# Kernel tuning notes

Measured on AMD Instinct MI355X. Metric: run time of the kernel, lower is better.

Reference implementation:

```python
import jax, jax.numpy as jnp
from jax import lax

D_MODEL = 2048
BATCH = 16
SEQ = 2048
DEPTH = 1
DEC_BATCH = 32
DEC_SEQ = 32
PAST_LEN = 4096

D_MIX = D_MODEL
D_ATTN = D_MIX // 2
D_LRU = D_MIX - D_ATTN
HEAD_DIM = 128
N_HEADS = D_ATTN // HEAD_DIM
N_LRU_BLOCKS = 8
LRU_BLOCK = D_LRU // N_LRU_BLOCKS
CONV_W = 4
LRU_C = 8.0
Q_BLOCK = 128
SPLITS = (D_ATTN, 2 * D_ATTN, 3 * D_ATTN, 3 * D_ATTN + N_HEADS,
          4 * D_ATTN + N_HEADS, 4 * D_ATTN + N_HEADS + D_LRU)
D_IN = 4 * D_ATTN + N_HEADS + 2 * D_LRU
ALPHA = (2.0 * DEPTH) ** 0.25
BETA = (8.0 * DEPTH) ** -0.25
LN_EPS = 1e-5
RMS_EPS = 1e-6


F32 = jnp.float32


def project(x, w_in, b_f):
    B, T, _ = x.shape
    z = jnp.einsum('btd,de->bte', x, w_in)
    o = SPLITS
    q = z[..., :o[0]].reshape(B, T, N_HEADS, HEAD_DIM)
    k = z[..., o[0]:o[1]].reshape(B, T, N_HEADS, HEAD_DIM)
    v = z[..., o[1]:o[2]].reshape(B, T, N_HEADS, HEAD_DIM)
    logf = jax.nn.log_sigmoid((z[..., o[2]:o[3]] + b_f).astype(F32))
    g_a = z[..., o[3]:o[4]]
    x_l = z[..., o[4]:o[5]]
    g_l = z[..., o[5]:]
    return q, k, v, logf, g_a, x_l, g_l


def fox_prompt(q, k, v, logf):
    B, S = q.shape[:2]
    scale = HEAD_DIM ** -0.5
    c = jnp.cumsum(logf, axis=1)
    cT = jnp.transpose(c, (0, 2, 1))
    nb = S // Q_BLOCK
    qb = jnp.transpose(q.reshape(B, nb, Q_BLOCK, N_HEADS, HEAD_DIM), (1, 0, 2, 3, 4))
    cb = jnp.transpose(c.reshape(B, nb, Q_BLOCK, N_HEADS), (1, 0, 3, 2))
    kpos = jnp.arange(S)

    def one_block(args):
        i, qi, ci = args
        s = jnp.einsum('bqhd,bkhd->bhqk', qi, k).astype(F32) * scale
        s = s + (ci[..., :, None] - cT[..., None, :])
        qpos = i * Q_BLOCK + jnp.arange(Q_BLOCK)
        mask = kpos[None, :] <= qpos[:, None]
        s = jnp.where(mask, s, -jnp.inf)
        p = jax.nn.softmax(s, axis=-1)
        return jnp.einsum('bhqk,bkhd->bqhd', p.astype(v.dtype), v)

    out = lax.map(one_block, (jnp.arange(nb), qb, cb))
    return jnp.transpose(out, (1, 0, 2, 3, 4)).reshape(B, S, N_HEADS, HEAD_DIM)


def fox_sample(q, k, v, logf, cache_k, cache_v, cache_logf):
    P = cache_k.shape[1]
    T = q.shape[1]
    scale = HEAD_DIM ** -0.5
    c_past = jnp.cumsum(cache_logf.astype(F32), axis=1)
    c_new = c_past[:, -1:, :] + jnp.cumsum(logf, axis=1)
    c_all = jnp.concatenate([c_past, c_new], axis=1)
    k_all = jnp.concatenate([cache_k, k.astype(cache_k.dtype)], axis=1)
    v_all = jnp.concatenate([cache_v, v.astype(cache_v.dtype)], axis=1)
    s = jnp.einsum('bqhd,bkhd->bhqk', q, k_all).astype(F32) * scale
    s = s + (jnp.transpose(c_new, (0, 2, 1))[..., :, None] - jnp.transpose(c_all, (0, 2, 1))[..., None, :])
    kpos = jnp.arange(P + T)
    qpos = P + jnp.arange(T)
    s = jnp.where(kpos[None, :] <= qpos[:, None], s, -jnp.inf)
    p = jax.nn.softmax(s, axis=-1)
    return jnp.einsum('bhqk,bkhd->bqhd', p.astype(v_all.dtype), v_all)


def rglru_branch(x_l, conv_hist, h0, reset_first, conv_w, conv_b, w_r, b_r, w_i, b_i, lru_lambda):
    B, T, _ = x_l.shape
    xpad = jnp.concatenate([conv_hist.astype(x_l.dtype), x_l], axis=1)
    xc = conv_b + xpad[:, 0:T] * conv_w[0]
    for j in range(1, CONV_W):
        xc = xc + xpad[:, j:j + T] * conv_w[j]
    new_hist = xpad[:, T:]
    xb = xc.reshape(B, T, N_LRU_BLOCKS, LRU_BLOCK)
    r = jax.nn.sigmoid((jnp.einsum('btnj,njk->btnk', xb, w_r).reshape(B, T, D_LRU) + b_r).astype(F32))
    i = jax.nn.sigmoid((jnp.einsum('btnj,njk->btnk', xb, w_i).reshape(B, T, D_LRU) + b_i).astype(F32))
    log_a = -LRU_C * r * jax.nn.softplus(-lru_lambda.astype(F32))
    a = jnp.exp(log_a)
    mult = jnp.sqrt(-jnp.expm1(2.0 * log_a))
    if reset_first:
        mult = jnp.where((jnp.arange(T) == 0)[None, :, None], 1.0, mult)
    u = mult * i * xc.astype(F32)

    def step(h, au):
        a_t, u_t = au
        h = a_t * h + u_t
        return h, h

    h_T, hs = lax.scan(step, h0.astype(F32), (jnp.swapaxes(a, 0, 1), jnp.swapaxes(u, 0, 1)))
    return jnp.swapaxes(hs, 0, 1).astype(x_l.dtype), h_T, new_hist


def group_rms(y, g, n_groups):
    B, T, D = y.shape
    yg = y.astype(F32).reshape(B, T, n_groups, D // n_groups)
    yg = yg * lax.rsqrt(jnp.mean(jnp.square(yg), axis=-1, keepdims=True) + RMS_EPS)
    return yg.reshape(B, T, D) * g.astype(F32)


def mix_and_norm(x, attn, lru, g_a, g_l, g_attn, g_lru, w_out, ln_g, ln_b):
    B, T, _ = x.shape
    ya = group_rms(attn.reshape(B, T, D_ATTN), g_attn, N_HEADS) * jax.nn.silu(g_a.astype(F32))
    yl = group_rms(lru, g_lru, N_LRU_BLOCKS) * jax.nn.silu(g_l.astype(F32))
    ycat = jnp.concatenate([ya, yl], axis=-1).astype(x.dtype)
    out = jnp.einsum('bte,ed->btd', ycat, w_out)
    h = ALPHA * x.astype(F32) + out.astype(F32)
    mu = jnp.mean(h, axis=-1, keepdims=True)
    var = jnp.mean(jnp.square(h - mu), axis=-1, keepdims=True)
    return ((h - mu) * lax.rsqrt(var + LN_EPS) * ln_g + ln_b).astype(x.dtype)


def setup_inputs(seed: int = 0) -> dict:
    key = jax.random.key(seed)
    ks = jax.random.split(key, 22)
    nrm = jax.random.normal
    x_prompt = nrm(ks[0], (BATCH, SEQ, D_MODEL), F32)
    x_sample = nrm(ks[1], (DEC_BATCH, DEC_SEQ, D_MODEL), F32)
    cache_k = nrm(ks[2], (DEPTH, DEC_BATCH, PAST_LEN, N_HEADS, HEAD_DIM), F32)
    cache_v = nrm(ks[3], (DEPTH, DEC_BATCH, PAST_LEN, N_HEADS, HEAD_DIM), F32)
    head_bias = jnp.linspace(2.0, 7.0, N_HEADS, dtype=F32)
    cache_logf = jax.nn.log_sigmoid(nrm(ks[4], (DEPTH, DEC_BATCH, PAST_LEN, N_HEADS), F32) + head_bias)
    state_h = 0.5 * nrm(ks[5], (DEPTH, DEC_BATCH, D_LRU), F32)
    state_conv = nrm(ks[6], (DEPTH, DEC_BATCH, CONV_W - 1, D_LRU), F32)
    w_in = nrm(ks[7], (DEPTH, D_MODEL, D_IN), F32) * D_MODEL ** -0.5
    b_f = head_bias + 0.1 * nrm(ks[8], (DEPTH, N_HEADS), F32)
    conv_w = nrm(ks[9], (DEPTH, CONV_W, D_LRU), F32) * CONV_W ** -0.5
    conv_b = 0.01 * nrm(ks[10], (DEPTH, D_LRU), F32)
    w_r = nrm(ks[11], (DEPTH, N_LRU_BLOCKS, LRU_BLOCK, LRU_BLOCK), F32) * LRU_BLOCK ** -0.5
    b_r = 0.01 * nrm(ks[12], (DEPTH, D_LRU), F32)
    w_i = nrm(ks[13], (DEPTH, N_LRU_BLOCKS, LRU_BLOCK, LRU_BLOCK), F32) * LRU_BLOCK ** -0.5
    b_i = 0.01 * nrm(ks[14], (DEPTH, D_LRU), F32)
    a_target = jax.random.uniform(ks[15], (DEPTH, D_LRU), F32, minval=0.9, maxval=0.999)
    p = a_target ** (1.0 / LRU_C)
    lru_lambda = jnp.log(p) - jnp.log1p(-p)
    g_attn = 1.0 + 0.02 * nrm(ks[16], (DEPTH, D_ATTN), F32)
    g_lru = 1.0 + 0.02 * nrm(ks[17], (DEPTH, D_LRU), F32)
    w_out = nrm(ks[18], (DEPTH, D_MIX, D_MODEL), F32) * (D_MIX ** -0.5) * BETA
    ln_g = 1.0 + 0.02 * nrm(ks[19], (DEPTH, D_MODEL), F32)
    ln_b = 0.01 * nrm(ks[20], (DEPTH, D_MODEL), F32)
    return {'x_prompt': x_prompt, 'x_sample': x_sample, 'cache_k': cache_k, 'cache_v': cache_v,
            'cache_logf': cache_logf, 'state_h': state_h, 'state_conv': state_conv,
            'w_in': w_in, 'b_f': b_f, 'conv_w': conv_w, 'conv_b': conv_b, 'w_r': w_r, 'b_r': b_r,
            'w_i': w_i, 'b_i': b_i, 'lru_lambda': lru_lambda, 'g_attn': g_attn, 'g_lru': g_lru,
            'w_out': w_out, 'ln_g': ln_g, 'ln_b': ln_b}


def reference(x_prompt, x_sample, cache_k, cache_v, cache_logf, state_h, state_conv,
              w_in, b_f, conv_w, conv_b, w_r, b_r, w_i, b_i, lru_lambda,
              g_attn, g_lru, w_out, ln_g, ln_b):
    xp, xs = x_prompt, x_sample
    kp_l, vp_l, fp_l, hp_l, cp_l = [], [], [], [], []
    ks_l, vs_l, fs_l, hs_l, cs_l = [], [], [], [], []
    for l in range(DEPTH):
        lru_w = (conv_w[l], conv_b[l], w_r[l], b_r[l], w_i[l], b_i[l], lru_lambda[l])
        q, k, v, logf, g_a, x_l, g_l = project(xp, w_in[l], b_f[l])
        attn = fox_prompt(q, k, v, logf)
        hist0 = jnp.zeros((xp.shape[0], CONV_W - 1, D_LRU), xp.dtype)
        h0 = jnp.zeros((xp.shape[0], D_LRU), F32)
        lru, h_T, hist_T = rglru_branch(x_l, hist0, h0, True, *lru_w)
        kp_l.append(k); vp_l.append(v); fp_l.append(logf); hp_l.append(h_T); cp_l.append(hist_T)
        xp = mix_and_norm(xp, attn, lru, g_a, g_l, g_attn[l], g_lru[l], w_out[l], ln_g[l], ln_b[l])
        q, k, v, logf, g_a, x_l, g_l = project(xs, w_in[l], b_f[l])
        attn = fox_sample(q, k, v, logf, cache_k[l], cache_v[l], cache_logf[l])
        lru, h_T, hist_T = rglru_branch(x_l, state_conv[l], state_h[l], False, *lru_w)
        ks_l.append(k); vs_l.append(v); fs_l.append(logf); hs_l.append(h_T); cs_l.append(hist_T)
        xs = mix_and_norm(xs, attn, lru, g_a, g_l, g_attn[l], g_lru[l], w_out[l], ln_g[l], ln_b[l])
    k_prompt = jnp.stack(kp_l, 0)
    v_prompt = jnp.stack(vp_l, 0)
    logf_prompt = jnp.stack(fp_l, 0)
    h_prompt = jnp.stack(hp_l, 0)
    conv_prompt = jnp.stack(cp_l, 0)
    k_sample = jnp.stack(ks_l, 0)
    v_sample = jnp.stack(vs_l, 0)
    logf_sample = jnp.stack(fs_l, 0)
    h_sample = jnp.stack(hs_l, 0)
    conv_sample = jnp.stack(cs_l, 0)
    return (xp, xs, k_prompt, v_prompt, logf_prompt, h_prompt, conv_prompt,
            k_sample, v_sample, logf_sample, h_sample, conv_sample)
```

## Files before the change

kernel.hip:

```cpp
#include <hip/hip_runtime.h>
#include <hip/hip_bf16.h>
#include <cstdio>
#include <cstdint>

#ifndef MK_N_LAUNCHES
#define MK_N_LAUNCHES 1
#endif

namespace pg8 {
#define PG8_LAS __attribute__((address_space(3)))
typedef unsigned short bf16_t;
typedef short bf16x8 __attribute__((ext_vector_type(8)));
typedef float f32x4 __attribute__((ext_vector_type(4)));
typedef unsigned u32x4 __attribute__((ext_vector_type(4)));
constexpr int BM = 256, BK = 64, HALF = 128, HTB = HALF * BK * 2  , STAGE_BYTES = 8 * HTB, NXCD = 8, WGM = 8;

__host__ __device__ __forceinline__ int lds_byte(int r, int c) { const int st = (r >> 4) * 2 + (c >> 5), rr = r & 15, cc = c & 31, ob = rr * 64 + cc * 2; return st * 1024 + (ob ^ (((ob >> 9) & 1) << 5)); }
__host__ __device__ __forceinline__ void stage_rc(int b, int& R, int& C) { const int st = b / 1024, sb = b % 1024, swz = sb ^ (((sb >> 9) & 1) << 5); R = (st >> 1) * 16 + swz / 64; C = (st & 1) * 32 + (swz % 64) / 2; }
__host__ __device__ __forceinline__ int perm32(int rho) { const int n = rho >> 4, i = rho & 15; return 8 * (i >> 2) + 4 * n + (i & 3); }

struct Unit { int pm, pn; };
struct Gemm { const bf16_t* A; const bf16_t* Bt; int M, N, K; };

struct StaticOrder {
    int nM, nN, nwg, G, c;
    __host__ __device__ void init(int M, int N, int G_, int c_) { nM = M / BM; nN = N / BM; nwg = nM * nN; G = G_; c = c_; }
    __host__ __device__ bool next(int i, Unit& u) const {
        const long L = (long)i * G + c; if (L >= nwg) return false;
        int wgid = (int)L; { const int q = nwg / NXCD, r = nwg % NXCD, xcd = wgid % NXCD, off = wgid / NXCD; wgid = (xcd < r ? xcd * (q + 1) : r * (q + 1) + (xcd - r) * q) + off; }
        const int nig = WGM * nN, gid = wgid / nig, fm = gid * WGM, gsz = (nM - fm) < WGM ? (nM - fm) : WGM;
        u.pm = fm + ((wgid % nig) % gsz); u.pn = (wgid % nig) / gsz; return true;
    }
    __device__ __forceinline__ void a_ready(const Unit&) const {}
    __device__ __forceinline__ void done(const Unit&) const {}
};

__device__ __forceinline__ unsigned cvt_pk_bf16(float lo, float hi) { unsigned r; asm volatile("v_cvt_pk_bf16_f32 %0, %1, %2" : "=v"(r) : "v"(lo), "v"(hi)); return r; }
__device__ __forceinline__ float silu_f(float v) { return v * __builtin_amdgcn_rcpf(1.0f + __builtin_amdgcn_exp2f(-1.4426950408889634f * v)); }

struct EpiIn {
    static constexpr bool PERM = true, AFTER_DRAIN = false;
    bf16_t* act; size_t act_stride;
    float* kout_p; float* vout_p; float* kout_s; float* vout_s; float* conv_p; float* conv_s;
    __device__ __forceinline__ void operator()(const f32x4 (&acc)[2][2][4][2], const Unit& u, int wr, int wc, int fr, int fq) const {
        const int ty = u.pn >> 2, colt = (u.pn & 3) * BM;
        const int row0 = u.pm * BM + wr * 64 + fr, col0 = colt + wc * 32 + 8 * fq;
        const bool samp = u.pm >= 128; const int rofs = samp ? 32768 : 0;
        bf16_t* base = act + (size_t)ty * act_stride;
        float* fo = (ty == 1) ? (samp ? kout_s : kout_p) : ((ty == 2) ? (samp ? vout_s : vout_p) : nullptr);
        const bool do_silu = (ty == 3) || (ty == 5);
#pragma unroll
        for (int ai = 0; ai < 2; ++ai)
#pragma unroll
            for (int m = 0; m < 4; ++m) { const int row = row0 + ai * HALF + m * 16; bf16_t* rowp = base + (size_t)row * 1024 + col0;
#pragma unroll
                for (int bj = 0; bj < 2; ++bj) { f32x4 v0 = acc[ai][bj][m][0], v1 = acc[ai][bj][m][1];
                    if (fo) { float* fp = fo + (size_t)(row - rofs) * 1024 + col0 + bj * HALF; *(f32x4*)fp = v0; *(f32x4*)(fp + 4) = v1; }
                    if (ty == 4) {
                        const int rl = row - rofs; const int t = samp ? (rl & 31) : (rl & 2047); const int tl = samp ? 29 : 2045;
                        if (t >= tl) { float* cp = (samp ? conv_s + (size_t)((rl >> 5) * 3 + (t - tl)) * 1024 : conv_p + (size_t)((rl >> 11) * 3 + (t - tl)) * 1024) + col0 + bj * HALF;
                            *(f32x4*)cp = v0; *(f32x4*)(cp + 4) = v1; }
                    }
                    if (do_silu) { v0[0] = silu_f(v0[0]); v0[1] = silu_f(v0[1]); v0[2] = silu_f(v0[2]); v0[3] = silu_f(v0[3]); v1[0] = silu_f(v1[0]); v1[1] = silu_f(v1[1]); v1[2] = silu_f(v1[2]); v1[3] = silu_f(v1[3]); }
                    u32x4 w; w.x = cvt_pk_bf16(v0[0], v0[1]); w.y = cvt_pk_bf16(v0[2], v0[3]); w.z = cvt_pk_bf16(v1[0], v1[1]); w.w = cvt_pk_bf16(v1[2], v1[3]);
                    *(u32x4*)(rowp + bj * HALF) = w; } }
    }
};
struct EpiOut {
    static constexpr bool PERM = true, AFTER_DRAIN = false;
    bf16_t* O;
    __device__ __forceinline__ void operator()(const f32x4 (&acc)[2][2][4][2], const Unit& u, int wr, int wc, int fr, int fq) const {
        const int row0 = u.pm * BM + wr * 64 + fr, col0 = u.pn * BM + wc * 32 + 8 * fq;
#pragma unroll
        for (int ai = 0; ai < 2; ++ai)
#pragma unroll
            for (int m = 0; m < 4; ++m) { bf16_t* rowp = O + (size_t)(row0 + ai * HALF + m * 16) * 2048 + col0;
#pragma unroll
                for (int bj = 0; bj < 2; ++bj) { const f32x4 v0 = acc[ai][bj][m][0], v1 = acc[ai][bj][m][1];
                    u32x4 w; w.x = cvt_pk_bf16(v0[0], v0[1]); w.y = cvt_pk_bf16(v0[2], v0[3]); w.z = cvt_pk_bf16(v1[0], v1[1]); w.w = cvt_pk_bf16(v1[2], v1[3]);
                    *(u32x4*)(rowp + bj * HALF) = w; } }
    }
};

__device__ __forceinline__ void map_tiles(int L, int nM, int nN, Unit& u) {
    const int nwg = nM * nN; int wgid = L; { const int q = nwg / NXCD, r = nwg % NXCD, xcd = wgid % NXCD, off = wgid / NXCD; wgid = (xcd < r ? xcd * (q + 1) : r * (q + 1) + (xcd - r) * q) + off; }
    const int nig = WGM * nN, gid = wgid / nig, fm = gid * WGM, gsz = (nM - fm) < WGM ? (nM - fm) : WGM;
    u.pm = fm + ((wgid % nig) % gsz); u.pn = (wgid % nig) / gsz;
}
struct InMain {
    int G, c;
// ... 324 lines not shown
            for (int d0 = 0; d0 < 4; ++d0) { const float ga = __uint_as_float((unsigned)gq[r8][d0] << 16);
                const float v = o[d0][r] * rs[r] * gw[d0] * ga; const float vn = __shfl_xor(v, 1);
                if ((r32 & 1) == 0) *(unsigned*)(cur.Y + (size_t)orow * LDY + d0 * 32 + r32) = cvtpk(v, vn); } }
        asm volatile("" ::: "memory"); }
    __syncthreads();
#undef RESC
#undef KBASE
#undef MASKT
#undef SEAM_K0
#undef HALF_STEP
}
#undef ROW
#undef VMW
#undef VMWN
#undef SLOAD_H
#undef SWRITE_HK
#undef SWRITE_HV
#undef SWRITE_H

struct SwaItem { int bh, qb0, qb1; };
__device__ __forceinline__ SwaItem swa_decode(int L, int nbh, int nqb, int nx) {
    SwaItem it; int x;
    { const int xcd = L & 7, k = L >> 3, gi = k / nx, r = k - gi * nx; it.bh = gi * 8 + xcd; x = r; }
    it.qb0 = x; it.qb1 = nqb - 1 - x;
    return it;
}
struct PTensors { const bf16* Q; const bf16* K; const bf16* V; const float* Bias; const bf16* GA; bf16* Y; const float* gattn; };
__device__ __forceinline__ BlockRef swa_ref(const SwaItem& it, int pass, const PTensors& T) {
    const int qb = pass ? it.qb1 : it.qb0, b = it.bh >> 3, h = it.bh & 7; const size_t row0 = (size_t)b * 2048 + (size_t)qb * QB;
    BlockRef r; r.Q = T.Q + row0 * LDR + h * D; r.K = T.K + (size_t)b * 2048 * LDR + h * D; r.V = T.V + (size_t)b * 2048 * LDR + h * D;
    r.Bias = T.Bias + (size_t)it.bh * 2048; r.GA = T.GA + row0 * LDR + h * D; r.Y = T.Y + row0 * LDY + h * D; r.gattn = T.gattn + h * D; r.P0 = qb * QB;
    return r;
}
__device__ __forceinline__ void prompt_item(char* lds, const PTensors& T, int L) {
    constexpr int nqb = 8, nx = 4, nbh = 128;
    const SwaItem it = swa_decode(L, nbh, nqb, nx);
    const BlockRef b1 = swa_ref(it, 1, T);
    BlockRef cur = swa_ref(it, 0, T), nxt = b1;
    Seam S;
    causal_prime(cur, lds, S);
    int par = 0;
#pragma unroll 1
    for (int p = 0; p < 2; ++p) { causal_block(cur, nxt, lds, S, par); cur = b1; nxt = b1; par ^= 1; }
}
}

namespace sa {
using namespace pa;
constexpr int SA_BIAS = 131072, SA_WS = SA_BIAS + 4160 * 4, SA_M = SA_WS + 2048, SA_L = SA_M + 1024, SA_WT = SA_L + 1024, LDS_BYTES = SA_WT + 64;
constexpr float SQRTD = 11.313708498984761f, C2 = 1.4426950408889634f * SCALE;
struct STensors { const bf16* Q; const bf16* Kn; const bf16* Vn; const float* ck; const float* cv; const float* clogf; const float* logf_s; const bf16* GA; bf16* Y; const float* gattn; };

__device__ __forceinline__ void sm_step(f32x16& p, float& m_reg, float& l_reg, float& alpha, bf16x8& pa0, bf16x8& pa1) {
    float pmax = p[0];
#pragma unroll
    for (int r = 1; r < 16; ++r) pmax = fmaxf(pmax, p[r]);
    { auto rr = __builtin_amdgcn_permlane32_swap(__float_as_uint(pmax), __float_as_uint(pmax), false, false);
      pmax = fmaxf(__uint_as_float(rr[0]), __uint_as_float(rr[1])); }
    float mn;
    if (__builtin_expect(__all((pmax - m_reg) * SCALE <= THR), 1)) { mn = m_reg; alpha = 1.f; }
    else { mn = fmaxf(m_reg, pmax); alpha = __builtin_amdgcn_exp2f((m_reg - mn) * C2); m_reg = mn; }
    const float mnL = -mn * C2;
    float ps = 0.f;
#pragma unroll
    for (int r = 0; r < 16; ++r) { p[r] = __builtin_amdgcn_exp2f(fmaf(p[r], C2, mnL)); ps += p[r]; }
    { auto rr = __builtin_amdgcn_permlane32_swap(__float_as_uint(ps), __float_as_uint(ps), false, false);
      ps = __uint_as_float(rr[0]) + __uint_as_float(rr[1]); }
    l_reg = l_reg * alpha + ps;
#define PK4(P, B_, OUT) do { unsigned a0 = cvtpk(P[B_+0], P[B_+1]), a1 = cvtpk(P[B_+2], P[B_+3]);                          \
        unsigned b0 = cvtpk(P[B_+4], P[B_+5]), b1 = cvtpk(P[B_+6], P[B_+7]);                                             \
        auto r0 = __builtin_amdgcn_permlane32_swap(a0, b0, false, false); auto r1 = __builtin_amdgcn_permlane32_swap(a1, b1, false, false); \
        u32x4 w = {r0[0], r1[0], r0[1], r1[1]}; OUT = *reinterpret_cast<bf16x8*>(&w); } while (0)
    PK4(p, 0, pa0); PK4(p, 8, pa1);
#undef PK4
}

// ... 143 lines not shown
#pragma unroll
        for (int d0 = 0; d0 < 4; ++d0) gw[d0] = T.gattn[h * 128 + d0 * 32 + r32];
        const bf16* gap = T.GA + (size_t)b * 32 * 1024 + h * 128; bf16* yp = T.Y + (size_t)b * 32 * 2048 + h * 128;
        unsigned short gq[16][4];
#pragma unroll
        for (int r = 0; r < 16; ++r) { const int orow = crow(r, hi);
#pragma unroll
            for (int d0 = 0; d0 < 4; ++d0) gq[r][d0] = *(const unsigned short*)(gap + (size_t)orow * 1024 + d0 * 32 + r32); }
#pragma unroll
        for (int r = 0; r < 16; ++r) { const int orow = crow(r, hi);
#pragma unroll
            for (int d0 = 0; d0 < 4; ++d0) { const float ga = __uint_as_float((unsigned)gq[r][d0] << 16);
                const float v = o[d0][r] * rs[r] * gw[d0] * ga; const float vn = __shfl_xor(v, 1);
                if ((r32 & 1) == 0) *(unsigned*)(yp + (size_t)orow * 2048 + d0 * 32 + r32) = cvtpk(v, vn); } }
    }
    __syncthreads();
#undef SA_ISSUE
#undef SA_WRITE_K
#undef SA_WRITE_V
#undef SA_VMW
#undef SA_LGW
#undef SA_QKT
#undef SA_RESC
#undef SA_TRRD
#undef SA_PV
#undef SA_OWR
#undef SA_OAD
}
}

namespace lru {
using namespace pa;
constexpr int WP = 272;
constexpr int L_WR = 0, L_WI = 128 * WP, L_CW = 2 * 128 * WP, L_CST = L_CW + 5 * 128 * 4, L_XA = L_CST + 4 * 128 * 4, L_XU = L_XA + 2 * 8 * 32 * 4, L_CAR = L_XU + 2 * 8 * 32 * 4, LDS_BYTES = L_CAR + 2 * 128 * 4;
struct LTensors { const bf16* XL; const bf16* GL; bf16* Y; const bf16* WrT; const bf16* WiT; const float* conv_w; const float* conv_b; const float* b_r; const float* b_i; const float* lam; const float* g_lru;
                  const float* state_h; const float* state_conv; float* h_p; float* h_s; };

__device__ __forceinline__ void load_weights(char* lds, const LTensors& T, int n) {
    int tid = threadIdx.x; asm volatile("" : "+v"(tid));
#pragma unroll
    for (int i = 0; i < 4; ++i) { const int ch = tid + 512 * i, row = ch >> 4, c16 = ch & 15;
        *(u32x4*)(lds + L_WR + row * WP + c16 * 16) = *(const u32x4*)((const char*)(T.WrT + (size_t)n * 16384) + row * 256 + c16 * 16);
        *(u32x4*)(lds + L_WI + row * WP + c16 * 16) = *(const u32x4*)((const char*)(T.WiT + (size_t)n * 16384) + row * 256 + c16 * 16); }
    for (int i = tid; i < 5 * 128; i += 512) { const int d = i >> 7, c = i & 127; ((float*)(lds + L_CW))[i] = (d < 4) ? T.conv_w[d * 1024 + n * 128 + c] : T.conv_b[n * 128 + c]; }
    if (tid < 128) { const int c = n * 128 + tid; float* cst = (float*)(lds + L_CST);
        cst[tid] = T.b_r[c]; cst[128 + tid] = T.b_i[c]; const float lam = T.lam[c]; cst[256 + tid] = 8.0f * (fmaxf(-lam, 0.f) + log1pf(expf(-fabsf(lam)))); cst[384 + tid] = T.g_lru[c]; }
    if (tid < 256) ((float*)(lds + L_CAR))[tid] = 0.f;
}
template <bool SAMPLE>
__device__ __forceinline__ void tile_afrags(const char* lds, const bf16* xl, int t0, const float* hist, bf16x8 (&af)[8], int r32, int hi) {
    const float* cw = (const float*)(lds + L_CW);
#pragma unroll
    for (int kh = 0; kh < 2; ++kh) {
        bf16x8 raw[4][4];
#pragma unroll
        for (int k4 = 0; k4 < 4; ++k4)
#pragma unroll
            for (int d = 0; d < 4; ++d) { const int tt = r32 - 3 + d; raw[k4][d] = (bf16x8){0, 0, 0, 0, 0, 0, 0, 0};
                if (t0 + tt >= 0) raw[k4][d] = *(const bf16x8*)(xl + (ptrdiff_t)tt * 1024 + (kh * 4 + k4) * 16 + hi * 8); }
#pragma unroll
        for (int k4 = 0; k4 < 4; ++k4) { const int ks = kh * 4 + k4, c8 = ks * 16 + hi * 8;
            f32x4 x0 = *(const f32x4*)(cw + 4 * 128 + c8), x1 = *(const f32x4*)(cw + 4 * 128 + c8 + 4);
#pragma unroll
            for (int d = 0; d < 4; ++d) { const int tt = r32 - 3 + d; const bf16x8 rw = raw[k4][d];
                f32x4 v0 = (f32x4){__uint_as_float((unsigned)(unsigned short)rw[0] << 16), __uint_as_float((unsigned)(unsigned short)rw[1] << 16), __uint_as_float((unsigned)(unsigned short)rw[2] << 16), __uint_as_float((unsigned)(unsigned short)rw[3] << 16)};
                f32x4 v1 = (f32x4){__uint_as_float((unsigned)(unsigned short)rw[4] << 16), __uint_as_float((unsigned)(unsigned short)rw[5] << 16), __uint_as_float((unsigned)(unsigned short)rw[6] << 16), __uint_as_float((unsigned)(unsigned short)rw[7] << 16)};
                if (SAMPLE) { if (t0 + tt < 0) { const float* hp = hist + (size_t)(tt + 3) * 1024 + c8; v0 = *(const f32x4*)hp; v1 = *(const f32x4*)(hp + 4); } }
// ... 19 lines not shown
        f1.x = (c1 && (j >> 1) == 0) ? one : 0u; f1.y = (c1 && (j >> 1) == 1) ? one : 0u; f1.z = (c1 && (j >> 1) == 2) ? one : 0u; f1.w = (c1 && (j >> 1) == 3) ? one : 0u;
        ax = __builtin_amdgcn_mfma_f32_32x32x16_bf16(af[2 * cb], *reinterpret_cast<bf16x8*>(&f0), ax, 0, 0, 0);
        ax = __builtin_amdgcn_mfma_f32_32x32x16_bf16(af[2 * cb + 1], *reinterpret_cast<bf16x8*>(&f1), ax, 0, 0, 0); }
    const float* cst = (const float*)(lds + L_CST) + cb * 32 + r32;
    const float cbr = cst[0], cbi = cst[128], csp = cst[256];
    const bool first = first0 && (hi == 0);
#pragma unroll
    for (int r = 0; r < 16; ++r) {
        const float rg = __builtin_amdgcn_rcpf(1.0f + __builtin_amdgcn_exp2f(-1.4426950408889634f * (ar[r] + cbr)));
        const float ig = __builtin_amdgcn_rcpf(1.0f + __builtin_amdgcn_exp2f(-1.4426950408889634f * (ai[r] + cbi)));
        const float av = __builtin_amdgcn_exp2f(-1.4426950408889634f * csp * rg);
        float mult = __builtin_amdgcn_sqrtf(fmaxf(fmaf(-av, av, 1.0f), 0.f));
        if (r == 0 && first) mult = 1.0f;
        ar[r] = av; ai[r] = mult * ig * ax[r]; }
    float Ag[4], Ug[4];
#pragma unroll
    for (int gl = 0; gl < 4; ++gl) { const int r0 = 4 * gl;
        float pa = ar[r0], pu = ai[r0];
#pragma unroll
        for (int k = 1; k < 4; ++k) { pu = fmaf(ar[r0 + k], pu, ai[r0 + k]); pa = ar[r0 + k] * pa; ar[r0 + k] = pa; ai[r0 + k] = pu; }
        Ag[gl] = pa; Ug[gl] = pu; }
    float GA = 1.0f, GU = 0.f;
#pragma unroll
    for (int gl = 0; gl < 4; ++gl) { const int r0 = 4 * gl;
        const float oA = __shfl_xor(Ag[gl], 32), oU = __shfl_xor(Ug[gl], 32);
        const float sA0 = hi ? oA : Ag[gl], sU0 = hi ? oU : Ug[gl], sA1 = hi ? Ag[gl] : oA, sU1 = hi ? Ug[gl] : oU;
        const float GA1 = sA0 * GA, GU1 = fmaf(sA0, GU, sU0);
        const float mA = hi ? GA1 : GA, mU = hi ? GU1 : GU;
#pragma unroll
        for (int k = 0; k < 4; ++k) { PU[r0 + k] = fmaf(ar[r0 + k], mU, ai[r0 + k]); PA[r0 + k] = ar[r0 + k] * mA; }
        GA = sA1 * GA1; GU = fmaf(sA1, GU1, sU1); }
    tA = GA; tU = GU;
}
__device__ __forceinline__ void tile_out(const char* lds, f32x16 (&H)[4], const bf16* gl, bf16* y, int r32, int hi) {
    const float* cst = (const float*)(lds + L_CST) + 384 + r32;
    const float cg0 = cst[0], cg1 = cst[32], cg2 = cst[64], cg3 = cst[96];
#pragma unroll
    for (int rh = 0; rh < 2; ++rh) {
        unsigned short gq[8][4];
#pragma unroll
        for (int r8 = 0; r8 < 8; ++r8) { const int tt = crow(rh * 8 + r8, hi);
#pragma unroll
            for (int cb = 0; cb < 4; ++cb) gq[r8][cb] = *(const unsigned short*)(gl + (size_t)tt * 1024 + cb * 32 + r32); }
#pragma unroll
        for (int r8 = 0; r8 < 8; ++r8) { const int r = rh * 8 + r8; float s = 0.f;
#pragma unroll
            for (int cb = 0; cb < 4; ++cb) s = fmaf(H[cb][r], H[cb][r], s);
            s += __shfl_xor(s, 1); s += __shfl_xor(s, 2); s += __shfl_xor(s, 4); s += __shfl_xor(s, 8); s += __shfl_xor(s, 16);
            const float rs = __builtin_amdgcn_rsqf(s * (1.0f / 128.0f) + 1e-6f); const int tt = crow(r, hi);
#pragma unroll
            for (int cb = 0; cb < 4; ++cb) { const float g = __uint_as_float((unsigned)gq[r8][cb] << 16);
                const float v = H[cb][r] * rs * (cb == 0 ? cg0 : (cb == 1 ? cg1 : (cb == 2 ? cg2 : cg3))) * g; const float vn = __shfl_xor(v, 1);
                if ((r32 & 1) == 0) *(unsigned*)(y + (size_t)tt * 2048 + cb * 32 + r32) = cvtpk(v, vn); } }
        asm volatile("" ::: "memory"); }
}
__device__ __forceinline__ void prompt_unit(char* lds, const LTensors& T, int b, int n) {
    const int tid = threadIdx.x, wid = __builtin_amdgcn_readfirstlane(tid >> 6); const int lane0 = tid & 63;
    load_weights(lds, T, n);
    __syncthreads();
    float* XA = (float*)(lds + L_XA); float* XU = (float*)(lds + L_XU); float* CAR = (float*)(lds + L_CAR);
#pragma unroll 1
    for (int ch = 0; ch < 8; ++ch) {
        int lane = lane0; asm volatile("" : "+v"(lane)); const int r32 = lane & 31, hi = lane >> 5;
        const int t0 = ch * 256 + wid * 32; const size_t row = (size_t)b * 2048 + t0;
        bf16x8 af[8];
        tile_afrags<false>(lds, T.XL + row * 1024 + n * 128, t0, nullptr, af, r32, hi);
        f32x16 H[4];
#pragma unroll
        for (int cb = 0; cb < 4; ++cb) { const int par = cb & 1, c = cb * 32 + r32;
            f32x16 PA, PU; float tA, tU;
            cb_maps(lds, af, cb, t0 == 0, PA, PU, tA, tU, r32, hi);
            if (hi == 0) { XA[(par * 8 + wid) * 32 + r32] = tA; XU[(par * 8 + wid) * 32 + r32] = tU; }
            __syncthreads();
            float hin = CAR[(ch & 1) * 128 + c];
            for (int w2 = 0; w2 < wid; ++w2) hin = fmaf(XA[(par * 8 + w2) * 32 + r32], hin, XU[(par * 8 + w2) * 32 + r32]);
#pragma unroll
            for (int r = 0; r < 16; ++r) H[cb][r] = fmaf(PA[r], hin, PU[r]);
            if (wid == 7 && hi == 1) { CAR[((ch + 1) & 1) * 128 + c] = H[cb][15]; if (ch == 7) T.h_p[(size_t)b * 1024 + n * 128 + c] = H[cb][15]; } }
        { int r32v = r32, hiv = hi; asm volatile("" : "+v"(r32v), "+v"(hiv)); tile_out(lds, H, T.GL + row * 1024 + n * 128, T.Y + row * 2048 + 1024 + n * 128, r32v, hiv); }
    }
    __syncthreads();
}
__device__ __forceinline__ void sample_unit(char* lds, const LTensors& T, int n) {
    const int tid = threadIdx.x, wid = __builtin_amdgcn_readfirstlane(tid >> 6); const int lane0 = tid & 63;
    load_weights(lds, T, n);
    __syncthreads();
#pragma unroll 1
    for (int bi = 0; bi < 4; ++bi) { const int b = wid + 8 * bi;
        int lane = lane0; asm volatile("" : "+v"(lane)); const int r32 = lane & 31, hi = lane >> 5; const size_t row = 32768 + (size_t)b * 32;
        bf16x8 af[8];
        tile_afrags<true>(lds, T.XL + row * 1024 + n * 128, 0, T.state_conv + (size_t)b * 3 * 1024 + n * 128, af, r32, hi);
        f32x16 H[4];
#pragma unroll
        for (int cb = 0; cb < 4; ++cb) { const int c = n * 128 + cb * 32 + r32;
            f32x16 PA, PU; float tA, tU;
            cb_maps(lds, af, cb, false, PA, PU, tA, tU, r32, hi);
            const float hin = T.state_h[(size_t)b * 1024 + c];
#pragma unroll
            for (int r = 0; r < 16; ++r) H[cb][r] = fmaf(PA[r], hin, PU[r]);
            if (hi == 1) T.h_s[(size_t)b * 1024 + c] = H[cb][15]; }
        { int r32v = r32, hiv = hi; asm volatile("" : "+v"(r32v), "+v"(hiv)); tile_out(lds, H, T.GL + row * 1024 + n * 128, T.Y + row * 2048 + 1024 + n * 128, r32v, hiv); }
    }
    __syncthreads();
}
}

constexpr int NWAVES = 8;
constexpr int N_LAUNCHES = MK_N_LAUNCHES;
constexpr int PER_PHASE = 5;
constexpr int DM = 2048, SEQ = 2048, NB = 16, DB = 32, DS = 32, PAST = 4096, NH = 8, HD = 128, DA = 1024, DL = 1024;
constexpr int MP = NB * SEQ, MS = DB * DS, M = MP + MS;
constexpr int D_IN = 6152, NIN = 6144;
constexpr float LN_EPS = 1e-5f, ALPHA = 1.189207115002721f;
constexpr size_t O_YP = 0, O_YS = O_YP + (size_t)MP * DM, O_KP = O_YS + (size_t)MS * DM, O_VP = O_KP + (size_t)MP * DA, O_FP = O_VP + (size_t)MP * DA,
                 O_HP = O_FP + (size_t)MP * NH, O_CP = O_HP + (size_t)NB * DL, O_KS = O_CP + (size_t)NB * 3 * DL, O_VS = O_KS + (size_t)MS * DA, O_FS = O_VS + (size_t)MS * DA,
                 O_HS = O_FS + (size_t)MS * NH, O_CS = O_HS + (size_t)DB * DL, O_END = O_CS + (size_t)DB * 3 * DL;
static_assert(O_END == 138878976, "d_out size");
constexpr size_t MiB = 1u << 20;
constexpr size_t WS_CTL = 0, CTL_ZERO_BYTES = 1 * MiB;
constexpr size_t WS_WIN = 2 * MiB;
constexpr size_t WS_WOUT = 26 * MiB;
constexpr size_t WS_WR = 34 * MiB, WS_WI = 34 * MiB + 512 * 1024;
constexpr size_t WS_BIAS = 35 * MiB;
constexpr size_t WS_XB = 40 * MiB;
constexpr size_t ACT_BYTES = (size_t)M * 1024 * 2;
constexpr size_t WS_ACT = 172 * MiB;
constexpr size_t WS_YC = WS_ACT + 6 * ACT_BYTES;
constexpr size_t WS_END = WS_YC + (size_t)M * 2048 * 2;
static_assert(ACT_BYTES == 66 * MiB && WS_XB + (size_t)M * 2048 * 2 <= WS_ACT, "ws map");
constexpr int CW_TMO = 0, CW_CODE = 1, CW_BAR = 4096, CW_QUEUE = 8192;
constexpr int PH_BYTES = 153600;
constexpr int LDSCTL_OFF = PH_BYTES, MISC_OFF = LDSCTL_OFF + 320, LDS_BYTES = 155648;
static_assert(MISC_OFF + 128 <= LDS_BYTES && sa::LDS_BYTES <= PH_BYTES && lru::LDS_BYTES <= PH_BYTES && pa::LDS_BYTES <= PH_BYTES && pg8::STAGE_BYTES <= PH_BYTES, "LDS map");

// ... 173 lines not shown
    }

    if (IN(1)) {
        if (bx >= G - 16) {
            const int bh = (bx - (G - 16)) * NWAVES + wave, b = bh >> 3, h = bh & 7;
            const float* lf = out + O_FP + ((size_t)b * SEQ + 32 * lane) * NH + h;
            float v[32];
#pragma unroll
            for (int k = 0; k < 32; ++k) v[k] = lf[k * NH];
#pragma unroll
            for (int k = 1; k < 32; ++k) v[k] += v[k - 1];
            float incl = v[31];
#pragma unroll
            for (int off = 1; off < 64; off <<= 1) { const float t = __shfl_up(incl, off); if (lane >= off) incl += t; }
            const float excl = incl - v[31];
            float* bo = BIAS + (size_t)bh * SEQ + 32 * lane;
#pragma unroll
            for (int k = 0; k < 32; k += 4) *(f32x4*)(bo + k) = (f32x4){-(v[k] + excl) * sa::SQRTD, -(v[k + 1] + excl) * sa::SQRTD, -(v[k + 2] + excl) * sa::SQRTD, -(v[k + 3] + excl) * sa::SQRTD};
        }
        REP(1) {
        pg8::Gemm g{XB, WinT, M, NIN, DM}; pg8::InMain S{G, bx};
        pg8::EpiIn E{ACT, ACT_EL, out + O_KP, out + O_VP, out + O_KS, out + O_VS, out + O_CP, out + O_CS};
        pg8::gemm_phase<pg8::EpiIn, pg8::InMain, true, true>(ldsl, g, S, E);
        }
        GRID_BAR(1);
    }

    if (IN(2)) {
        lru::LTensors LT{(const pa::bf16*)XL, (const pa::bf16*)GL, (pa::bf16*)YC, (const pa::bf16*)WrT, (const pa::bf16*)WiT, args.in[9], args.in[10], args.in[12], args.in[14], args.in[15], args.in[17],
                         args.in[5], args.in[6], out + O_HP, out + O_HS};
        const pa::PTensors PT{(const pa::bf16*)QB, (const pa::bf16*)KBf, (const pa::bf16*)VBf, BIAS, (const pa::bf16*)GA, (pa::bf16*)YC, args.in[16]};
        const sa::STensors ST{(const pa::bf16*)(QB + (size_t)MP * 1024), (const pa::bf16*)(KBf + (size_t)MP * 1024), (const pa::bf16*)(VBf + (size_t)MP * 1024), args.in[2], args.in[3], args.in[4],
                              out + O_FS, (const pa::bf16*)(GA + (size_t)MP * 1024), (pa::bf16*)(YC + (size_t)MP * 2048), args.in[16]};
        constexpr int N_LRU = 136, N_PA = 512, N_SA = 256, N_TAIL = 96, PA_GATED = 416;
        gu32* qdone = ctl + CW_QUEUE + 64 * 15;
#define QUEUE_LOOP(qidx, nitems, BODY) do { gu32* qctr_ = ctl + CW_QUEUE + 64 * (qidx); \
            for (int k_ = 0;; ++k_) { if (tid == 0) MISC[16 + (k_ & 1)] = __hip_atomic_fetch_add(qctr_, 1u, RLX_AGENT); __syncthreads(); \
                const int item = (int)MISC[16 + (k_ & 1)]; if (item >= (nitems)) break; BODY; } __syncthreads(); } while (0)
        if (bx < N_TAIL) {
            pg8::Gemm g{XB, WinT, M, NIN, DM}; pg8::OneUnit S{104 + (bx >> 2), bx & 3};
            pg8::EpiIn E{ACT, ACT_EL, out + O_KP, out + O_VP, out + O_KS, out + O_VS, out + O_CP, out + O_CS};
            pg8::gemm_phase<pg8::EpiIn, pg8::OneUnit, true, true>(ldsl, g, S, E);
            VM_WAIT(); __syncthreads();
            if (tid == 0) { __builtin_amdgcn_fence(__ATOMIC_RELEASE, "agent"); VM_WAIT(); (void)__hip_atomic_fetch_add(qdone, 1u, RLX_AGENT); }
            QUEUE_LOOP(2, N_SA, sa::sample_unit((char*)lds, item >> 3, item & 7, ST));
        }
        QUEUE_LOOP(0, N_LRU, { if (item < 128) lru::prompt_unit((char*)lds, LT, item >> 3, item & 7); else lru::sample_unit((char*)lds, LT, item - 128); });
        QUEUE_LOOP(1, N_PA, {
            if (item >= PA_GATED) {
                if (tid == 0) { unsigned sp = 0; while (__hip_atomic_load(qdone, RLX_AGENT) < (unsigned)N_TAIL) { __builtin_amdgcn_s_sleep(2); if (++sp > (1u << 22)) { __hip_atomic_store(ctl + CW_TMO, 0x51u, RLX_AGENT); break; } }
                    __builtin_amdgcn_fence(__ATOMIC_ACQUIRE, "agent"); VM_WAIT(); }
                __syncthreads(); }
            pa::prompt_item((char*)lds, PT, item); });
        QUEUE_LOOP(2, N_SA, sa::sample_unit((char*)lds, item >> 3, item & 7, ST));
        GRID_BAR(2);
    }

    if (IN(3)) {
        REP(3) {
        pg8::Gemm g{YC, WoutT, MP, DM, DM}; pg8::StaticOrder S; S.init(MP, DM, G, bx);
        pg8::EpiOut E{XB};
        pg8::gemm_phase<pg8::EpiOut, pg8::StaticOrder, true, true>(ldsl, g, S, E);
        }
        GRID_BAR(3);
    }

    if (IN(4)) {
        const float* ln_g = args.in[19]; const float* ln_b = args.in[20];
        if (bx < 32) {
            pg8::Gemm g{YC, WoutT, M, DM, DM}; pg8::OneUnit S{128 + (bx >> 3), bx & 7};
            pg8::EpiOut E{XB};
            pg8::gemm_phase<pg8::EpiOut, pg8::OneUnit, true, true>(ldsl, g, S, E);
        }
        f32x4 gv[8], bv[8];
#pragma unroll
        for (int j = 0; j < 8; ++j) { gv[j] = *(const f32x4*)(ln_g + 4 * lane + 256 * j); bv[j] = *(const f32x4*)(ln_b + 4 * lane + 256 * j); }
#define LN_ROW(m) do { const float* xr = (((m) < MP) ? x_p + (size_t)(m) * DM : x_s + (size_t)((m) - MP) * DM) + 4 * lane; \
            const bf16* orow = XB + (size_t)(m) * DM + 4 * lane; float* yr = out + O_YP + (size_t)(m) * DM + 4 * lane; \
            f32x4 v[8]; float s = 0.f; \
            _Pragma("unroll") for (int j = 0; j < 8; ++j) { const f32x4 xv = *(const f32x4*)(xr + 256 * j); const uint2 ob = *(const uint2*)(orow + 256 * j); \
                const f32x4 ov = {__uint_as_float(ob.x << 16), __uint_as_float(ob.x & 0xffff0000u), __uint_as_float(ob.y << 16), __uint_as_float(ob.y & 0xffff0000u)}; \
                v[j] = xv * ALPHA + ov; s += (v[j][0] + v[j][1]) + (v[j][2] + v[j][3]); } \
            const float mean = wave_sum(s) * (1.f / DM); float s2 = 0.f; \
            _Pragma("unroll") for (int j = 0; j < 8; ++j) { v[j] = v[j] - mean; s2 += (v[j][0] * v[j][0] + v[j][1] * v[j][1]) + (v[j][2] * v[j][2] + v[j][3] * v[j][3]); } \
            const float rstd = 1.f / sqrtf(wave_sum(s2) * (1.f / DM) + LN_EPS); \
            _Pragma("unroll") for (int j = 0; j < 8; ++j) *(f32x4*)(yr + 256 * j) = v[j] * rstd * gv[j] + bv[j]; } while (0)
        QUEUE_LOOP(3, MP / 64, { for (int r8 = 0; r8 < 8; ++r8) { const int m = item * 64 + r8 * 8 + wave; LN_ROW(m); } });
// ... 34 lines not shown
```

Baseline: 1.683 ms.

## Stream prompt attention blocks individually and prefetch LRU gates into LDS via DMA

Prompt attention work is reorganised from 512 paired q-block items into 1024 single-block items. Each workgroup keeps pulling the next block from the queue and chains it through causal_block, so the next block's loads overlap the current one across item boundaries. Gating on the tail GEMM now depends on which batch-head a block touches rather than on a fixed item index. The RG-LRU output stage also prefetches its SiLU gate tile into LDS with global_load_lds DMA before the compute instead of doing scattered 2-byte global loads afterwards, at the cost of 64KB more LDS. Probe hooks (PROBE_KVSTORE2, PROBE_REPEAT) are added as well.

Result: no change. 1.656 ms (-1.6%).

```diff
diff --git a/kernel.hip b/kernel.hip
--- a/kernel.hip
+++ b/kernel.hip
@@ -55,7 +55,11 @@
             for (int m = 0; m < 4; ++m) { const int row = row0 + ai * HALF + m * 16; bf16_t* rowp = base + (size_t)row * 1024 + col0;
 #pragma unroll
                 for (int bj = 0; bj < 2; ++bj) { f32x4 v0 = acc[ai][bj][m][0], v1 = acc[ai][bj][m][1];
-                    if (fo) { float* fp = fo + (size_t)(row - rofs) * 1024 + col0 + bj * HALF; *(f32x4*)fp = v0; *(f32x4*)(fp + 4) = v1; }
+                    if (fo) { float* fp = fo + (size_t)(row - rofs) * 1024 + col0 + bj * HALF; *(f32x4*)fp = v0; *(f32x4*)(fp + 4) = v1;
+#if defined(PROBE_KVSTORE2)
+                        { float* fp2 = fp; asm volatile("" : "+v"(fp2) :: "memory"); *(f32x4*)fp2 = v0; *(f32x4*)(fp2 + 4) = v1; }
+#endif
+                    }
                     if (ty == 4) {
                         const int rl = row - rofs; const int t = samp ? (rl & 31) : (rl & 2047); const int tl = samp ? 29 : 2045;
                         if (t >= tl) { float* cp = (samp ? conv_s + (size_t)((rl >> 5) * 3 + (t - tl)) * 1024 : conv_p + (size_t)((rl >> 11) * 3 + (t - tl)) * 1024) + col0 + bj * HALF;
@@ -446,16 +450,9 @@
     r.Bias = T.Bias + (size_t)it.bh * 2048; r.GA = T.GA + row0 * LDR + h * D; r.Y = T.Y + row0 * LDY + h * D; r.gattn = T.gattn + h * D; r.P0 = qb * QB;
     return r;
 }
-__device__ __forceinline__ void prompt_item(char* lds, const PTensors& T, int L) {
-    constexpr int nqb = 8, nx = 4, nbh = 128;
-    const SwaItem it = swa_decode(L, nbh, nqb, nx);
-    const BlockRef b1 = swa_ref(it, 1, T);
-    BlockRef cur = swa_ref(it, 0, T), nxt = b1;
-    Seam S;
-    causal_prime(cur, lds, S);
-    int par = 0;
-#pragma unroll 1
-    for (int p = 0; p < 2; ++p) { causal_block(cur, nxt, lds, S, par); cur = b1; nxt = b1; par ^= 1; }
+__device__ __forceinline__ BlockRef block_ref(int p, const PTensors& T) {
+    SwaItem it; it.bh = p & 127; it.qb0 = it.qb1 = 7 - (p >> 7);
+    return swa_ref(it, 0, T);
 }
 }
 
@@ -665,7 +662,7 @@
 namespace lru {
 using namespace pa;
 constexpr int WP = 272;
-constexpr int L_WR = 0, L_WI = 128 * WP, L_CW = 2 * 128 * WP, L_CST = L_CW + 5 * 128 * 4, L_XA = L_CST + 4 * 128 * 4, L_XU = L_XA + 2 * 8 * 32 * 4, L_CAR = L_XU + 2 * 8 * 32 * 4, LDS_BYTES = L_CAR + 2 * 128 * 4;
+constexpr int L_WR = 0, L_WI = 128 * WP, L_CW = 2 * 128 * WP, L_CST = L_CW + 5 * 128 * 4, L_XA = L_CST + 4 * 128 * 4, L_XU = L_XA + 2 * 8 * 32 * 4, L_CAR = L_XU + 2 * 8 * 32 * 4, L_GL = L_CAR + 2 * 128 * 4, LDS_BYTES = L_GL + 8 * 8192;
 struct LTensors { const bf16* XL; const bf16* GL; bf16* Y; const bf16* WrT; const bf16* WiT; const float* conv_w; const float* conv_b; const float* b_r; const float* b_i; const float* lam; const float* g_lru;
                   const float* state_h; const float* state_conv; float* h_p; float* h_s; };
 
@@ -751,27 +748,25 @@
         GA = sA1 * GA1; GU = fmaf(sA1, GU1, sU1); }
     tA = GA; tU = GU;
 }
-__device__ __forceinline__ void tile_out(const char* lds, f32x16 (&H)[4], const bf16* gl, bf16* y, int r32, int hi) {
+__device__ __forceinline__ void tile_gates_dma(char* lds, const bf16* gl, int wid, int lane) {
+#pragma unroll
+    for (int i = 0; i < 8; ++i)
+        __builtin_amdgcn_global_load_lds((const __attribute__((address_space(1))) unsigned*)(gl + (size_t)(4 * i + (lane >> 4)) * 1024 + (lane & 15) * 8),
+                                         (__attribute__((address_space(3))) unsigned*)(lds + L_GL + wid * 8192 + i * 1024), 16, 0, 0);
+}
+__device__ __forceinline__ void tile_out(const char* lds, f32x16 (&H)[4], const char* glt  , bf16* y, int r32, int hi) {
     const float* cst = (const float*)(lds + L_CST) + 384 + r32;
     const float cg0 = cst[0], cg1 = cst[32], cg2 = cst[64], cg3 = cst[96];
 #pragma unroll
-    for (int rh = 0; rh < 2; ++rh) {
-        unsigned short gq[8][4];
-#pragma unroll
-        for (int r8 = 0; r8 < 8; ++r8) { const int tt = crow(rh * 8 + r8, hi);
-#pragma unroll
-            for (int cb = 0; cb < 4; ++cb) gq[r8][cb] = *(const unsigned short*)(gl + (size_t)tt * 1024 + cb * 32 + r32); }
-#pragma unroll
-        for (int r8 = 0; r8 < 8; ++r8) { const int r = rh * 8 + r8; float s = 0.f;
-#pragma unroll
-            for (int cb = 0; cb < 4; ++cb) s = fmaf(H[cb][r], H[cb][r], s);
-            s += __shfl_xor(s, 1); s += __shfl_xor(s, 2); s += __shfl_xor(s, 4); s += __shfl_xor(s, 8); s += __shfl_xor(s, 16);
-            const float rs = __builtin_amdgcn_rsqf(s * (1.0f / 128.0f) + 1e-6f); const int tt = crow(r, hi);
-#pragma unroll
-            for (int cb = 0; cb < 4; ++cb) { const float g = __uint_as_float((unsigned)gq[r8][cb] << 16);
-                const float v = H[cb][r] * rs * (cb == 0 ? cg0 : (cb == 1 ? cg1 : (cb == 2 ? cg2 : cg3))) * g; const float vn = __shfl_xor(v, 1);
-                if ((r32 & 1) == 0) *(unsigned*)(y + (size_t)tt * 2048 + cb * 32 + r32) = cvtpk(v, vn); } }
-        asm volatile("" ::: "memory"); }
+    for (int r = 0; r < 16; ++r) { float s = 0.f; const int tt = crow(r, hi);
+#pragma unroll
+        for (int cb = 0; cb < 4; ++cb) s = fmaf(H[cb][r], H[cb][r], s);
+        s += __shfl_xor(s, 1); s += __shfl_xor(s, 2); s += __shfl_xor(s, 4); s += __shfl_xor(s, 8); s += __shfl_xor(s, 16);
+        const float rs = __builtin_amdgcn_rsqf(s * (1.0f / 128.0f) + 1e-6f);
+#pragma unroll
+        for (int cb = 0; cb < 4; ++cb) { const float g = __uint_as_float((unsigned)(*(const unsigned short*)(glt + tt * 256 + (cb * 32 + r32) * 2)) << 16);
+            const float v = H[cb][r] * rs * (cb == 0 ? cg0 : (cb == 1 ? cg1 : (cb == 2 ? cg2 : cg3))) * g; const float vn = __shfl_xor(v, 1);
+            if ((r32 & 1) == 0) *(unsigned*)(y + (size_t)tt * 2048 + cb * 32 + r32) = cvtpk(v, vn); } }
 }
 __device__ __forceinline__ void prompt_unit(char* lds, const LTensors& T, int b, int n) {
     const int tid = threadIdx.x, wid = __builtin_amdgcn_readfirstlane(tid >> 6); const int lane0 = tid & 63;
@@ -782,6 +777,7 @@
     for (int ch = 0; ch < 8; ++ch) {
         int lane = lane0; asm volatile("" : "+v"(lane)); const int r32 = lane & 31, hi = lane >> 5;
         const int t0 = ch * 256 + wid * 32; const size_t row = (size_t)b * 2048 + t0;
+        tile_gates_dma(lds, T.GL + row * 1024 + n * 128, wid, lane);
         bf16x8 af[8];
         tile_afrags<false>(lds, T.XL + row * 1024 + n * 128, t0, nullptr, af, r32, hi);
         f32x16 H[4];
@@ -796,7 +792,8 @@
 #pragma unroll
             for (int r = 0; r < 16; ++r) H[cb][r] = fmaf(PA[r], hin, PU[r]);
             if (wid == 7 && hi == 1) { CAR[((ch + 1) & 1) * 128 + c] = H[cb][15]; if (ch == 7) T.h_p[(size_t)b * 1024 + n * 128 + c] = H[cb][15]; } }
-        { int r32v = r32, hiv = hi; asm volatile("" : "+v"(r32v), "+v"(hiv)); tile_out(lds, H, T.GL + row * 1024 + n * 128, T.Y + row * 2048 + 1024 + n * 128, r32v, hiv); }
+        asm volatile("s_waitcnt vmcnt(0)" ::: "memory");
+        { int r32v = r32, hiv = hi; asm volatile("" : "+v"(r32v), "+v"(hiv)); tile_out(lds, H, lds + L_GL + wid * 8192, T.Y + row * 2048 + 1024 + n * 128, r32v, hiv); }
     }
     __syncthreads();
 }
@@ -807,6 +804,7 @@
 #pragma unroll 1
     for (int bi = 0; bi < 4; ++bi) { const int b = wid + 8 * bi;
         int lane = lane0; asm volatile("" : "+v"(lane)); const int r32 = lane & 31, hi = lane >> 5; const size_t row = 32768 + (size_t)b * 32;
+        tile_gates_dma(lds, T.GL + row * 1024 + n * 128, wid, lane);
         bf16x8 af[8];
         tile_afrags<true>(lds, T.XL + row * 1024 + n * 128, 0, T.state_conv + (size_t)b * 3 * 1024 + n * 128, af, r32, hi);
         f32x16 H[4];
@@ -818,7 +816,8 @@
 #pragma unroll
             for (int r = 0; r < 16; ++r) H[cb][r] = fmaf(PA[r], hin, PU[r]);
             if (hi == 1) T.h_s[(size_t)b * 1024 + c] = H[cb][15]; }
-        { int r32v = r32, hiv = hi; asm volatile("" : "+v"(r32v), "+v"(hiv)); tile_out(lds, H, T.GL + row * 1024 + n * 128, T.Y + row * 2048 + 1024 + n * 128, r32v, hiv); }
+        asm volatile("s_waitcnt vmcnt(0)" ::: "memory");
+        { int r32v = r32, hiv = hi; asm volatile("" : "+v"(r32v), "+v"(hiv)); tile_out(lds, H, lds + L_GL + wid * 8192, T.Y + row * 2048 + 1024 + n * 128, r32v, hiv); }
     }
     __syncthreads();
 }
@@ -1058,7 +1057,7 @@
         const pa::PTensors PT{(const pa::bf16*)QB, (const pa::bf16*)KBf, (const pa::bf16*)VBf, BIAS, (const pa::bf16*)GA, (pa::bf16*)YC, args.in[16]};
         const sa::STensors ST{(const pa::bf16*)(QB + (size_t)MP * 1024), (const pa::bf16*)(KBf + (size_t)MP * 1024), (const pa::bf16*)(VBf + (size_t)MP * 1024), args.in[2], args.in[3], args.in[4],
                               out + O_FS, (const pa::bf16*)(GA + (size_t)MP * 1024), (pa::bf16*)(YC + (size_t)MP * 2048), args.in[16]};
-        constexpr int N_LRU = 136, N_PA = 512, N_SA = 256, N_TAIL = 96, PA_GATED = 416;
+        constexpr int N_LRU = 136, N_PA = 1024, N_SA = 256, N_TAIL = 96;
         gu32* qdone = ctl + CW_QUEUE + 64 * 15;
 #define QUEUE_LOOP(qidx, nitems, BODY) do { gu32* qctr_ = ctl + CW_QUEUE + 64 * (qidx); \
             for (int k_ = 0;; ++k_) { if (tid == 0) MISC[16 + (k_ & 1)] = __hip_atomic_fetch_add(qctr_, 1u, RLX_AGENT); __syncthreads(); \
@@ -1072,13 +1071,28 @@
             QUEUE_LOOP(2, N_SA, sa::sample_unit((char*)lds, item >> 3, item & 7, ST));
         }
         QUEUE_LOOP(0, N_LRU, { if (item < 128) lru::prompt_unit((char*)lds, LT, item >> 3, item & 7); else lru::sample_unit((char*)lds, LT, item - 128); });
-        QUEUE_LOOP(1, N_PA, {
-            if (item >= PA_GATED) {
-                if (tid == 0) { unsigned sp = 0; while (__hip_atomic_load(qdone, RLX_AGENT) < (unsigned)N_TAIL) { __builtin_amdgcn_s_sleep(2); if (++sp > (1u << 22)) { __hip_atomic_store(ctl + CW_TMO, 0x51u, RLX_AGENT); break; } }
-                    __builtin_amdgcn_fence(__ATOMIC_ACQUIRE, "agent"); VM_WAIT(); }
-                __syncthreads(); }
-            pa::prompt_item((char*)lds, PT, item); });
+        {
+            gu32* qctr_ = ctl + CW_QUEUE + 64 * 1; int kq = 0;
+#define QFETCH(dst) do { if (tid == 0) MISC[16 + (kq & 1)] = __hip_atomic_fetch_add(qctr_, 1u, RLX_AGENT); __syncthreads(); dst = (int)MISC[16 + (kq & 1)]; ++kq; } while (0)
+#define PA_GATE(p) do { if (((p) & 127) >= 104) { if (tid == 0) { unsigned sp = 0; while (__hip_atomic_load(qdone, RLX_AGENT) < (unsigned)N_TAIL) { __builtin_amdgcn_s_sleep(2); if (++sp > (1u << 22)) { __hip_atomic_store(ctl + CW_TMO, 0x51u, RLX_AGENT); break; } } \
+                    __builtin_amdgcn_fence(__ATOMIC_ACQUIRE, "agent"); VM_WAIT(); } __syncthreads(); } } while (0)
+            int cur; QFETCH(cur);
+            if (cur < N_PA) {
+                PA_GATE(cur);
+                pa::BlockRef cb = pa::block_ref(cur, PT); pa::Seam S; pa::causal_prime(cb, (char*)lds, S); int par = 0;
+                for (;;) { int nxt; QFETCH(nxt); const bool more = nxt < N_PA; if (more) PA_GATE(nxt);
+                    const pa::BlockRef nb = more ? pa::block_ref(nxt, PT) : cb;
+                    pa::causal_block(cb, nb, (char*)lds, S, par);
+                    if (!more) break; cb = nb; par ^= 1; }
+            }
+            __syncthreads();
+#undef QFETCH
+#undef PA_GATE
+        }
         QUEUE_LOOP(2, N_SA, sa::sample_unit((char*)lds, item >> 3, item & 7, ST));
+        if (PROBE_REPEAT == 20) { GRID_BAR(2); QUEUE_LOOP(6, N_LRU, { if (item < 128) lru::prompt_unit((char*)lds, LT, item >> 3, item & 7); else lru::sample_unit((char*)lds, LT, item - 128); }); }
+        if (PROBE_REPEAT == 31) { GRID_BAR(2); QUEUE_LOOP(8, N_SA, sa::sample_unit((char*)lds, item >> 3, item & 7, ST)); }
+        if (PROBE_REPEAT == 32) { GRID_BAR(2); }
         GRID_BAR(2);
     }
 
```
